# Performance work log

Hardware: AMD Instinct MI355X
Metric: run time of the kernel (lower is better)

Reference implementation:

```python
import jax, jax.numpy as jnp
from jax import lax
import numpy as np

D_MODEL = 1024
BATCH = 32
SEQ = 2048
DEPTH = 2
DEC_BATCH = 16
DEC_SEQ = 32
PAST_LEN = 4096

CHUNK = 64
PLE_DIM = 256
MLA_HEADS = 8
NOPE_DIM = 64
ROPE_DIM = 32
V_DIM = 64
Q_LORA = 384
KV_LORA = 256
ROPE_THETA = 10000.0
Q_BLOCK = 128
ATTN_SCALE = (NOPE_DIM + ROPE_DIM) ** -0.5
HG_HEADS = 4
HG_DK = 128
HG_DV = 128
HG_FDIM = HG_HEADS * HG_DK
HG_IDIM = HG_HEADS * HG_DV
HG_BLOCK = 16
N_GROUPS = 4
EXPERTS_PER_GROUP = 8
N_EXPERTS = N_GROUPS * EXPERTS_PER_GROUP
TOP_K = 2
D_EXPERT = 512
MOE_BLOCK = 128
DN_ALPHA = (2 * DEPTH) ** 0.25
DN_BETA = (8 * DEPTH) ** -0.25
EPS = 1e-6
SPLITS = (Q_LORA, KV_LORA, ROPE_DIM, HG_FDIM, HG_FDIM, HG_IDIM, HG_IDIM, D_MODEL, D_MODEL)
D_IN = Q_LORA + KV_LORA + ROPE_DIM + 2 * HG_FDIM + 2 * HG_IDIM + 2 * D_MODEL


def layernorm(x, g, b):
    xf = x.astype(jnp.float32)
    mu = xf.mean(-1, keepdims=True)
    var = jnp.square(xf - mu).mean(-1, keepdims=True)
    return ((xf - mu) * lax.rsqrt(var + EPS)).astype(x.dtype) * g + b


def rmsnorm(x, g):
    xf = x.astype(jnp.float32)
    return (xf * lax.rsqrt(jnp.square(xf).mean(-1, keepdims=True) + EPS)).astype(x.dtype) * g


def rope(x, pos):
    half = ROPE_DIM // 2
    inv = ROPE_THETA ** (-jnp.arange(half, dtype=jnp.float32) / half)
    ang = pos.astype(jnp.float32)[:, None] * inv[None, :]
    shape = (1, x.shape[1]) + (1,) * (x.ndim - 3) + (half,)
    c, s = jnp.cos(ang).reshape(shape), jnp.sin(ang).reshape(shape)
    xf = x.astype(jnp.float32)
    x1, x2 = xf[..., :half], xf[..., half:]
    return jnp.concatenate([x1 * c - x2 * s, x2 * c + x1 * s], axis=-1).astype(x.dtype)


def mla_prompt_attention(q_nope, q_rope, ckv, k_rope, w_uk, w_uv):
    B, S = ckv.shape[:2]
    k_nope = jnp.einsum('bsc,chn->bshn', ckv, w_uk)
    v = jnp.einsum('bsc,chv->bshv', ckv, w_uv)
    nqb = S // Q_BLOCK
    key_chunk = jnp.arange(S) // CHUNK

    def block(args):
        qn, qr, j = args
        s = jnp.einsum('bqhn,bkhn->bhqk', qn, k_nope) + jnp.einsum('bqhr,bkr->bhqk', qr, k_rope)
        s = s.astype(jnp.float32) * ATTN_SCALE
        q_chunk = (j * Q_BLOCK + jnp.arange(Q_BLOCK)) // CHUNK
        mask = key_chunk[None, :] <= q_chunk[:, None]
        p = jax.nn.softmax(jnp.where(mask, s, -jnp.inf), axis=-1).astype(v.dtype)
        return jnp.einsum('bhqk,bkhv->bqhv', p, v)

    qn_b = q_nope.reshape(B, nqb, Q_BLOCK, MLA_HEADS, NOPE_DIM).swapaxes(0, 1)
    qr_b = q_rope.reshape(B, nqb, Q_BLOCK, MLA_HEADS, ROPE_DIM).swapaxes(0, 1)
    out = lax.map(block, (qn_b, qr_b, jnp.arange(nqb)))
    return out.swapaxes(0, 1).reshape(B, S, MLA_HEADS * V_DIM)


def mla_sample_attention(q_nope, q_rope, ckv_all, krope_all, w_uk, w_uv):
    B, L = q_nope.shape[:2]
    q_lat = jnp.einsum('bqhn,chn->bqhc', q_nope, w_uk)
    s = jnp.einsum('bqhc,bkc->bhqk', q_lat, ckv_all) + jnp.einsum('bqhr,bkr->bhqk', q_rope, krope_all)
    p = jax.nn.softmax(s.astype(jnp.float32) * ATTN_SCALE, axis=-1).astype(ckv_all.dtype)
    lat = jnp.einsum('bhqk,bkc->bqhc', p, ckv_all)
    out = jnp.einsum('bqhc,chv->bqhv', lat, w_uv)
    return out.reshape(B, L, MLA_HEADS * V_DIM)


def hgrn2_lower_bounds(hg_lb):
    c = jnp.cumsum(jax.nn.softmax(hg_lb.astype(jnp.float32), axis=0), axis=0)
    return c - c[0:1]


def hgrn2_features(f_pre, q_pre, i_pre, lb):
    B, L, _ = f_pre.shape
    z = f_pre.astype(jnp.float32).reshape(B, L, HG_HEADS, HG_DK)
    lb = lb.reshape(HG_HEADS, HG_DK)
    log_f = jnp.logaddexp(jnp.log(lb), jnp.log1p(-lb) + jax.nn.log_sigmoid(z))
    k = (1.0 - lb) * jax.nn.sigmoid(-z)
    q = jax.nn.silu(q_pre.astype(jnp.float32)).reshape(B, L, HG_HEADS, HG_DK)
    v = i_pre.astype(jnp.float32).reshape(B, L, HG_HEADS, HG_DV)
    return q, k, v, log_f


def hgrn2_block(q, k, v, log_f, S0):
    L = q.shape[1]
    b = jnp.cumsum(log_f, axis=1)
    inter = jnp.einsum('blhk,bhkv->blhv', q * jnp.exp(b), S0)
    diff = b[:, :, None] - b[:, None, :]
    causal = (jnp.arange(L)[:, None] >= jnp.arange(L)[None, :])[None, :, :, None, None]
    decay = jnp.exp(jnp.where(causal, diff, -jnp.inf))
    A = jnp.einsum('bthk,btshk,bshk->bhts', q, decay, k)
    o = inter + jnp.einsum('bhts,bshv->bthv', A, v)
    b_end = b[:, -1]
    S = jnp.exp(b_end)[..., None] * S0 + jnp.einsum('bshk,bshv->bhkv', k * jnp.exp(b_end[:, None] - b), v)
    return o, S


def hgrn2_prompt(q, k, v, log_f):
    B, L = q.shape[:2]
    nb = L // HG_BLOCK

    def to_blocks(t):
        return t.reshape((B, nb, HG_BLOCK) + t.shape[2:]).swapaxes(0, 1)

    def step(S, blk):
        qb, kb, vb, fb = blk
        o, S = hgrn2_block(qb, kb, vb, fb, S)
        return S, o

    S0 = jnp.zeros((B, HG_HEADS, HG_DK, HG_DV), jnp.float32)
    S, o = lax.scan(step, S0, (to_blocks(q), to_blocks(k), to_blocks(v), to_blocks(log_f)))
    return o.swapaxes(0, 1).reshape(B, L, HG_HEADS, HG_DV), S


def moe_dispatch(xt, eidx, wts, w1, w3, w2):
    T, D = xt.shape
    A = T * TOP_K
    flat_e = eidx.reshape(A).astype(jnp.int32)
    flat_tok = jnp.repeat(jnp.arange(T, dtype=jnp.int32), TOP_K)
    flat_w = wts.reshape(A)
    order = jnp.argsort(flat_e)
    se, stok, sw = flat_e[order], flat_tok[order], flat_w[order]
    counts = jnp.zeros((N_EXPERTS,), jnp.int32).at[flat_e].add(1)
    start = jnp.cumsum(counts) - counts
    padded = (counts + MOE_BLOCK - 1) // MOE_BLOCK * MOE_BLOCK
    pend = jnp.cumsum(padded)
    pstart = pend - padded
    pos = pstart[se] + jnp.arange(A, dtype=jnp.int32) - start[se]
    n_blk = (A + N_EXPERTS * (MOE_BLOCK - 1) + MOE_BLOCK - 1) // MOE_BLOCK
    buf = jnp.zeros((n_blk * MOE_BLOCK, D), xt.dtype).at[pos].set(xt[stok])
    blk_e = jnp.searchsorted(pend, jnp.arange(n_blk, dtype=jnp.int32) * MOE_BLOCK, side='right')
    blk_e = jnp.minimum(blk_e, N_EXPERTS - 1)

    def expert_block(args):
        xb, e = args
        h = jax.nn.silu(xb @ w1[e]) * (xb @ w3[e])
        return h @ w2[e]

    out = lax.map(expert_block, (buf.reshape(n_blk, MOE_BLOCK, D), blk_e)).reshape(n_blk * MOE_BLOCK, D)
    return jnp.zeros((T, D), xt.dtype).at[stok].add(out[pos] * sw[:, None].astype(xt.dtype))


def hier_moe(x, w_rg, w_re, w1, w3, w2):
    B, L, D = x.shape
    xt = x.reshape(B * L, D)
    T = B * L
    g_prob = jax.nn.softmax((xt @ w_rg).astype(jnp.float32), axis=-1)
    g_top, g_idx = lax.top_k(g_prob, 1)
    e_logits = (xt @ w_re).astype(jnp.float32).reshape(T, N_GROUPS, EXPERTS_PER_GROUP)
    e_logits = jnp.take_along_axis(e_logits, g_idx[:, :, None], axis=1)[:, 0]
    e_top, e_idx = lax.top_k(jax.nn.softmax(e_logits, axis=-1), TOP_K)
    e_top = e_top / e_top.sum(-1, keepdims=True)
    wts = g_top * e_top
    eidx = g_idx * EXPERTS_PER_GROUP + e_idx
    return moe_dispatch(xt, eidx, wts, w1, w3, w2).reshape(B, L, D)


def trunk_layer(x, ple, pos, lp, lb, cache):
    B, L, _ = x.shape
    proj = x @ lp['w_in']
    cq, ckv, kr, f_pre, q_pre, i_pre, g_pre, ga, gb = jnp.split(proj, np.cumsum(SPLITS)[:-1].tolist(), axis=-1)
    q = (rmsnorm(cq, lp['q_norm']) @ lp['w_uq']).reshape(B, L, MLA_HEADS, NOPE_DIM + ROPE_DIM)
    q_nope, q_rope = q[..., :NOPE_DIM], rope(q[..., NOPE_DIM:], pos)
    ckv = rmsnorm(ckv, lp['kv_norm'])
    kr = rope(kr, pos)
    hq, hk, hv, hlogf = hgrn2_features(f_pre, q_pre, i_pre, lb)
    if cache is None:
        a = mla_prompt_attention(q_nope, q_rope, ckv, kr, lp['w_uk'], lp['w_uv'])
        o, S = hgrn2_prompt(hq, hk, hv, hlogf)
    else:
        ckv_all = jnp.concatenate([cache[0], ckv], axis=1)
        kr_all = jnp.concatenate([cache[1], kr], axis=1)
        a = mla_sample_attention(q_nope, q_rope, ckv_all, kr_all, lp['w_uk'], lp['w_uv'])
        o, S = hgrn2_block(hq, hk, hv, hlogf, cache[2].astype(jnp.float32))
    o = o * lax.rsqrt(jnp.square(o).mean(-1, keepdims=True) + EPS) * lp['hg_norm'].reshape(HG_HEADS, HG_DV).astype(jnp.float32)
    o = o * jax.nn.silu(g_pre.astype(jnp.float32)).reshape(B, L, HG_HEADS, HG_DV)
    o = o.reshape(B, L, HG_IDIM).astype(x.dtype)
    merged = jax.nn.sigmoid(ga) * (a @ lp['w_br_a']) + jax.nn.sigmoid(gb) * (o @ lp['w_br_b'])
    x = layernorm(DN_ALPHA * x + merged @ lp['w_out'], lp['ln1_g'], lp['ln1_b'])
    moe_out = hier_moe(x, lp['w_rg'], lp['w_re'], lp['w1'], lp['w3'], lp['w2'])
    ple_term = jax.nn.sigmoid(x @ lp['w_ple_gate']) * (ple @ lp['w_ple'])
    x = layernorm(DN_ALPHA * x + moe_out + ple_term, lp['ln2_g'], lp['ln2_b'])
    return x, ckv, kr, S.astype(x.dtype)


def setup_inputs(seed: int = 0) -> dict:
    key = jax.random.key(seed)
    ks = jax.random.split(key, 40)

    def nrm(k, shape, scale):
        return jax.random.normal(k, shape, jnp.float32) * scale

    col_scale = jnp.concatenate([
        jnp.ones((Q_LORA + KV_LORA + ROPE_DIM + 2 * HG_FDIM,), jnp.float32),
        jnp.full((HG_IDIM,), DN_BETA, jnp.float32),
        jnp.ones((HG_IDIM + 2 * D_MODEL,), jnp.float32)])
    return {
        'x_prompt': nrm(ks[0], (BATCH, SEQ, D_MODEL), 1.0),
# ... rest of the reference not shown
```

## Files before the change

### kernel.hip

```cpp
#include <hip/hip_runtime.h>
#include <hip/hip_cooperative_groups.h>
#include <stdint.h>
#include <stdio.h>
namespace cg = cooperative_groups;

#define DEVI __device__ __forceinline__
typedef unsigned short bf16_t;
typedef short bf16x8 __attribute__((ext_vector_type(8)));
typedef float f32x4 __attribute__((ext_vector_type(4)));
typedef float f32x16 __attribute__((ext_vector_type(16)));

constexpr int NTOK = 66048, TP = 65536, TS = 512;
constexpr int NCH = NTOK / 32;
constexpr int KPAD = 4160;
constexpr float DN_ALPHA = 1.4142135623730951f;
constexpr float EPS = 1e-6f;
constexpr float QSCALE = 0.10206207261596575f * 1.4426950408889634f;

constexpr size_t OUT_Y = 0;
constexpr size_t OUT_CKV_P = 67633152ull;
constexpr size_t OUT_KR_P = 101187584ull;
constexpr size_t OUT_ST_P = 105381888ull;
constexpr size_t OUT_CKV_S = 109576192ull;
constexpr size_t OUT_KR_S = 109838336ull;
// ... 36 lines not shown
constexpr size_t O_HO = O_KN + al(SZ_G);
constexpr size_t O_CCB = O_HO + al(SZ_G);
constexpr size_t WS_END = O_CCB + 16ull * 4096 * 256 * 2;
constexpr size_t O_VT = O_CQ;
constexpr size_t O_KNS = O_VT + al(SZ_VT);
constexpr size_t O_VTS = O_KNS + al(SZ_KNS);
constexpr size_t O_AO = O_VTS + al(SZ_VTS);
constexpr size_t O_MG = O_QB;
constexpr size_t O_PRE = O_G;
constexpr size_t O_WE = O_VTS;
constexpr size_t O_H = O_WE + al(SZ_WE);
constexpr size_t O_YM = O_H + al(SZ_H);
static_assert(O_AO + SZ_G <= O_KRB, "AO");
static_assert(O_AO >= O_VTS + SZ_VTS, "AO2");
static_assert(O_MG + SZ_XB <= O_KN, "MG");
static_assert(O_PRE + SZ_PRE <= O_WE, "PRE");
static_assert(O_YM + SZ_YM <= WS_END, "YM");
static_assert(WS_END <= (1ull << 30), "workspace");

struct Params { const float* in[31]; float* out_; unsigned char* ws_; };
typedef const __attribute__((address_space(4))) unsigned char* KAP;
#define PIN(i) (*(const float* const __attribute__((address_space(4)))*)(KA + 8 * (i)))

enum { I_XP = 0, I_XS, I_PP, I_PS, I_CCKV, I_CKR, I_ST, I_LN0G, I_LN0B, I_WIN, I_QN, I_WUQ, I_KVN, I_WUK, I_WUV, I_HGLB, I_HGN,
       I_WBRA, I_WBRB, I_WOUT, I_LN1G, I_LN1B, I_WRG, I_WRE, I_WE1, I_WE3, I_WE2, I_WPLE, I_WPG, I_LN2G, I_LN2B };

DEVI float bf2f(bf16_t h) { return __uint_as_float(((uint32_t)h) << 16); }
DEVI bf16_t f2bf(float f) { uint32_t u = __float_as_uint(f); u += 0x7fffu + ((u >> 16) & 1u); return (bf16_t)(u >> 16); }
typedef float f32x2_t __attribute__((ext_vector_type(2)));
typedef __bf16 bf16x2_t __attribute__((ext_vector_type(2)));
DEVI uint32_t pack2(float lo, float hi) { f32x2_t v = {lo, hi}; bf16x2_t b = __builtin_convertvector(v, bf16x2_t); return __builtin_bit_cast(uint32_t, b); }
DEVI float lo2f(uint32_t u) { return __uint_as_float(u << 16); }
DEVI float hi2f(uint32_t u) { return __uint_as_float(u & 0xffff0000u); }
DEVI float wave_sum(float v) {
#pragma unroll
  for (int o = 32; o; o >>= 1) v += __shfl_xor(v, o);
  return v;
}
DEVI float sigmoidf_(float x) { return 1.f / (1.f + __expf(-x)); }
DEVI float siluf_(float x) { return x / (1.f + __expf(-x)); }
DEVI f32x4 mfma16(bf16x8 a, bf16x8 b, f32x4 c) { return __builtin_amdgcn_mfma_f32_16x16x32_bf16(a, b, c, 0, 0, 0); }
DEVI f32x16 mfma32(bf16x8 a, bf16x8 b, f32x16 c) { return __builtin_amdgcn_mfma_f32_32x32x16_bf16(a, b, c, 0, 0, 0); }
DEVI bf16x8 mk8(uint32_t a, uint32_t b, uint32_t c, uint32_t d) { uint4 u = make_uint4(a, b, c, d); return *(bf16x8*)&u; }
DEVI bf16x8 mk8(uint2 lo, uint2 hi) { uint4 u = make_uint4(lo.x, lo.y, hi.x, hi.y); return *(bf16x8*)&u; }

constexpr int SMEM_GEMM = 2 * 2 * 128 * 72 * 2;
constexpr int SMEM_TOTAL = SMEM_GEMM + 2048;

template <bool SWAP, class RP>
DEVI void gemm_main(const int TIDX, const int BIDX, const int GDIM, f32x4 (&acc)[4][4], RP rowoff, const bf16_t* __restrict__ Bt, int ldb, int K, unsigned char* smem) {
  const int tid = TIDX;
  const int lane = tid & 63, w = tid >> 6, wr = w >> 1, wc = w & 1, li = lane & 15, lg = lane >> 4;
  const unsigned char* abase = rowoff.base;
  const unsigned char* bbase = (const unsigned char*)Bt;
  const uint32_t schunk = (uint32_t)((lane & 7) ^ (((lane >> 4) + 4 * (w & 1)) & 7)) * 16u;
  uint32_t ao0, ao1, ao2, ao3;
  const int rsub = w * 8 + (lane >> 3);
  ao0 = rowoff(rsub) + schunk; ao1 = rowoff(rsub + 32) + schunk; ao2 = rowoff(rsub + 64) + schunk; ao3 = rowoff(rsub + 96) + schunk;
  const uint32_t bo = (uint32_t)(rsub * ldb) * 2u + schunk, bstep = (uint32_t)(32 * ldb) * 2u;
  unsigned char* sbase = smem + w * 1024;
#define GM_STAGE(kt_, buf_)                                                                                                       \
  {                                                                                                                              \
    unsigned char* da_ = sbase + (buf_) * 32768;                                                                                 \
    unsigned char* db_ = da_ + 16384;                                                                                            \
    const uint32_t ko_ = (uint32_t)(kt_) * 128u;                                                                                 \
    __builtin_amdgcn_global_load_lds((const unsigned*)(abase + ao0 + ko_), (unsigned*)(da_), 16, 0, 0);                         \
    __builtin_amdgcn_global_load_lds((const unsigned*)(abase + ao1 + ko_), (unsigned*)(da_ + 4096), 16, 0, 0);                  \
    __builtin_amdgcn_global_load_lds((const unsigned*)(abase + ao2 + ko_), (unsigned*)(da_ + 8192), 16, 0, 0);                  \
    __builtin_amdgcn_global_load_lds((const unsigned*)(abase + ao3 + ko_), (unsigned*)(da_ + 12288), 16, 0, 0);                 \
    __builtin_amdgcn_global_load_lds((const unsigned*)(bbase + bo + ko_), (unsigned*)(db_), 16, 0, 0);                          \
// ... 131 lines not shown
  }
}
DEVI int pos_index(int row) { return row < TP ? (row & 2047) : 2048 + ((row - TP) & 31); }

DEVI void phase_prep(const int TIDX, const int BIDX, const int GDIM, KAP KA, unsigned char* WSB, float* OUTB, unsigned char* smem) {
  float* tile = (float*)smem;
  bf16_t* WS = (bf16_t*)(WSB + O_WS);
  const int tid = TIDX, gtid = BIDX * 256 + tid, gsz = GDIM * 256;
  if (gtid < 512) ((int*)(WSB + O_CNT))[gtid] = 0;
  if (gtid < 512) ((uint32_t*)(WSB + O_XB + (size_t)NTOK * 2048))[gtid] = 0u;
  for (int i = gtid; i < 2080 * 16; i += gsz) {
    const int pi = i >> 4, k = i & 15;
    const int pos = pi < 2048 ? pi : 4096 + (pi - 2048);
    const float inv = exp2f(-(float)k * (13.287712379549449f / 16.f));
    const float ang = (float)pos * inv;
    double rev = (double)ang * 0.15915494309189535;
    rev -= __builtin_rint(rev);
    const float fr = (float)rev;
    float2 cs = make_float2(__builtin_amdgcn_cosf(fr), __builtin_amdgcn_sinf(fr));
    ((float2*)(WSB + O_ROPE))[i] = cs;
  }
  for (int i = gtid; i < 2 * 36 * 1024; i += gsz) {
    const int l = i / (36 * 1024), r = i % (36 * 1024), c = r >> 10, k = r & 1023;
    float v = c < 4 ? PIN(I_WRG)[((size_t)l * 1024 + k) * 4 + c] : PIN(I_WRE)[((size_t)l * 1024 + k) * 32 + (c - 4)];
    ((float*)(WSB + O_WR))[i] = v;
  }
  for (int i = gtid; i < 2 * 16 * 4096 * 8; i += gsz) {
    const int e = i * 4, lb = e / (4096 * 32), r = e % (4096 * 32);
    const float4 v = *(const float4*)(PIN(I_CKR) + (size_t)e);
    *(uint2*)((bf16_t*)(WSB + O_KRS) + (size_t)lb * KPAD * 32 + r) = make_uint2(pack2(v.x, v.y), pack2(v.z, v.w));
  }
  {
    const int lane = tid & 63, wid = BIDX * 4 + (tid >> 6), nw = GDIM * 4;
    for (int row = wid; row < NTOK; row += nw) {
      const float* src = row < TP ? PIN(I_XP) + (size_t)row * 1024 : PIN(I_XS) + (size_t)(row - TP) * 1024;
      float4 v[4];
#pragma unroll
      for (int j = 0; j < 4; ++j) v[j] = *(const float4*)(src + j * 256 + lane * 4);
      ln_inplace(v, PIN(I_LN0G), PIN(I_LN0B), lane);
      store_row(v, OUTB + (size_t)row * 1024, (bf16_t*)(WSB + O_XB) + (size_t)row * 1024, lane);
    }
  }
  for (int l = 0; l < 2; ++l) {
    bf16_t* W = WS + (size_t)l * WO_END;
    run_transpose(TIDX, BIDX, GDIM, PIN(I_WIN) + (size_t)l * 1024 * 4768, 4768, 1024, 2816, W + WO_IN, 1, nullptr, tile);
    run_transpose(TIDX, BIDX, GDIM, PIN(I_WIN) + (size_t)l * 1024 * 4768, 4768, 1024, 2048, W + WO_G, 2, nullptr, tile);
    run_transpose(TIDX, BIDX, GDIM, PIN(I_WUQ) + (size_t)l * 384 * 768, 768, 384, 768, W + WO_UQ, 3, PIN(I_QN) + l * 384, tile);
    run_transpose(TIDX, BIDX, GDIM, PIN(I_WUK) + (size_t)l * 256 * 512, 512, 256, 512, W + WO_KV, 0, nullptr, tile);
    run_transpose(TIDX, BIDX, GDIM, PIN(I_WUV) + (size_t)l * 256 * 512, 512, 256, 512, W + WO_KV + 512 * 256, 0, nullptr, tile);
    run_transpose(TIDX, BIDX, GDIM, PIN(I_WBRA) + (size_t)l * 512 * 1024, 1024, 512, 1024, W + WO_BRA, 0, nullptr, tile);
    run_transpose(TIDX, BIDX, GDIM, PIN(I_WBRB) + (size_t)l * 512 * 1024, 1024, 512, 1024, W + WO_BRB, 0, nullptr, tile);
    run_transpose(TIDX, BIDX, GDIM, PIN(I_WOUT) + (size_t)l * 1024 * 1024, 1024, 1024, 1024, W + WO_OUT, 0, nullptr, tile);
    run_transpose(TIDX, BIDX, GDIM, PIN(I_WPG) + (size_t)l * 1024 * 1024, 1024, 1024, 1024, W + WO_PG, 0, nullptr, tile);
    run_transpose(TIDX, BIDX, GDIM, PIN(I_WPLE) + (size_t)l * 256 * 1024, 1024, 256, 1024, W + WO_PLE, 0, nullptr, tile);
  }
}

DEVI void phase_p1(const int TIDX, const int BIDX, const int GDIM, KAP KA, unsigned char* WSB, float* OUTB, int l, unsigned char* smem) {
  const bf16_t* XB = (const bf16_t*)(WSB + O_XB);
  const bf16_t* W = (const bf16_t*)(WSB + O_WS) + (size_t)l * WO_END + WO_IN;
  bf16_t* CQ = (bf16_t*)(WSB + O_CQ);
  float* CKR = (float*)(WSB + O_CKR);
  bf16_t* FQ = (bf16_t*)(WSB + O_FQ);
  bf16_t* VT2 = (bf16_t*)(WSB + O_VT2);
  bf16_t* G = (bf16_t*)(WSB + O_G);
  for (int item = (BIDX & 7) * (GDIM >> 3) + (BIDX >> 3); item < 516 * 22; item += GDIM) {
    const int mt = item / 22, nt = item % 22, m0 = mt * 128;
    f32x4 acc[4][4];
    zero_acc(acc);
    RowLin rp{(const unsigned char*)(XB + (size_t)m0 * 1024), 2048};
    if (nt >= 14 && nt < 18) {
      gemm_main<false>(TIDX, BIDX, GDIM, acc, rp, W + (size_t)nt * 128 * 1024, 1024, 1024, smem);
      const int h = nt - 14, lane = TIDX & 63, w = TIDX >> 6;
// ... 140 lines not shown
        }
#pragma unroll
        for (int j = 0; j < 8; ++j) pk[j] = pack2(bt[2 * j], bt[2 * j + 1]);
        if (half == 0) EBp[(size_t)cid * 128 + k] = __expf(bend);
        uint4* dst = (uint4*)(KHT + ((size_t)cid * 128 + k) * 32 + half * 16);
        dst[0] = make_uint4(pk[0], pk[1], pk[2], pk[3]);
        dst[1] = make_uint4(pk[4], pk[5], pk[6], pk[7]);
      }
      __syncthreads();
      if (tid < 64) {
        const int c = lane & 31, hh = lane >> 5;
        f32x16 am;
        const float zf = zero_f();
#pragma unroll
        for (int r = 0; r < 16; ++r) am[r] = zf;
#pragma unroll
        for (int st = 0; st < 8; ++st) {
          const bf16x8 a = *(const bf16x8*)(sQ + c * 136 + st * 16 + hh * 8);
          const bf16x8 bb = *(const bf16x8*)(sK + c * 136 + st * 16 + hh * 8);
          am = mfma32(a, bb, am);
        }
#pragma unroll
        for (int r = 0; r < 16; ++r) {
          const int t = (r & 3) + 8 * (r >> 2) + 4 * hh;
          AM[((size_t)cid * 32 + t) * 32 + c] = f2bf(c <= t ? am[r] : 0.f);
        }
      }
      __syncthreads();
    }
  }
  {
    const float* src = PIN(I_CCKV) + (size_t)l * 16 * 4096 * 256;
    bf16_t* CCB = (bf16_t*)(WSB + O_CCB);
    for (size_t i = (size_t)BIDX * 256 + tid; i < 16ull * 4096 * 64; i += (size_t)GDIM * 256) {
      const float4 v = *(const float4*)(src + i * 4);
      *(uint2*)(CCB + i * 4) = make_uint2(pack2(v.x, v.y), pack2(v.z, v.w));
    }
  }
  {
    const float* CKR = (const float*)(WSB + O_CKR);
    bf16_t* CKVN = (bf16_t*)(WSB + O_CKVN);
    bf16_t* KRB = (bf16_t*)(WSB + O_KRB);
    bf16_t* KRS = (bf16_t*)(WSB + O_KRS) + (size_t)l * 16 * KPAD * 32;
    const float* kvn = PIN(I_KVN) + l * 256;
    const int wid = BIDX * 4 + (tid >> 6), nw = GDIM * 4;
    for (int row = wid; row < NTOK; row += nw) {
      const float* src = CKR + (size_t)row * 288;
      const float4 v = *(const float4*)(src + lane * 4);
      float ss = wave_sum(v.x * v.x + v.y * v.y + v.z * v.z + v.w * v.w);
      const float rs = rsqrtf(ss * (1.f / 256.f) + EPS);
      const float4 g = *(const float4*)(kvn + lane * 4);
      const float4 o = make_float4(v.x * rs * g.x, v.y * rs * g.y, v.z * rs * g.z, v.w * rs * g.w);
      float* oc = row < TP ? OUTB + OUT_CKV_P + ((size_t)l * TP + row) * 256 : OUTB + OUT_CKV_S + ((size_t)l * TS + (row - TP)) * 256;
      *(float4*)(oc + lane * 4) = o;
      *(uint2*)(CKVN + (size_t)row * 256 + lane * 4) = make_uint2(pack2(o.x, o.y), pack2(o.z, o.w));
      if (lane < 16) {
        const float x1 = src[256 + lane], x2 = src[272 + lane];
        const float2 cs = ROPE[(size_t)pos_index(row) * 16 + lane];
        const float o1 = x1 * cs.x - x2 * cs.y, o2 = x2 * cs.x + x1 * cs.y;
        float* ok = row < TP ? OUTB + OUT_KR_P + ((size_t)l * TP + row) * 32 : OUTB + OUT_KR_S + ((size_t)l * TS + (row - TP)) * 32;
        ok[lane] = o1;
        ok[16 + lane] = o2;
        bf16_t* kb = row < TP ? KRB + (size_t)row * 32 : KRS + ((size_t)((row - TP) >> 5) * KPAD + 4096 + ((row - TP) & 31)) * 32;
        kb[lane] = f2bf(o1);
        kb[16 + lane] = f2bf(o2);
      }
    }
  }
}

DEVI void phase_p3(const int TIDX, const int BIDX, const int GDIM, KAP KA, unsigned char* WSB, float* OUTB, int l, unsigned char* smem) {
  const bf16_t* W = (const bf16_t*)(WSB + O_WS) + (size_t)l * WO_END + WO_KV;
  const bf16_t* CKVN = (const bf16_t*)(WSB + O_CKVN);
  bf16_t* KN = (bf16_t*)(WSB + O_KN);
  bf16_t* VT = (bf16_t*)(WSB + O_VT);
  bf16_t* KNS = (bf16_t*)(WSB + O_KNS);
  bf16_t* VTS = (bf16_t*)(WSB + O_VTS);
  const bf16_t* cache = (const bf16_t*)(WSB + O_CCB);
  for (int i = BIDX * 256 + TIDX; i < 16 * 8 * 64 * 4; i += GDIM * 256) {
    const uint32_t z = __float_as_uint(zero_f());
    *(uint4*)(VTS + (size_t)(i >> 2) * KPAD + 4128 + (i & 3) * 8) = make_uint4(z, z, z, z);
  }
  for (int item = (BIDX & 7) * (GDIM >> 3) + (BIDX >> 3); item < (516 + 512) * 8; item += GDIM) {
    const int mt = item >> 3, nt = item & 7;
    const bool is_cache = mt >= 516;
    const int m0 = is_cache ? (mt - 516) * 128 : mt * 128;
    f32x4 acc[4][4];
    zero_acc(acc);
    bf16_t* kdst; bf16_t* vdst; size_t ldv; int key0;
    if (is_cache) { const int b = m0 >> 12; key0 = m0 & 4095; kdst = KNS + ((size_t)b * KPAD + key0) * 512; vdst = VTS + (size_t)b * 8 * 64 * KPAD; ldv = KPAD; }
    else if (m0 >= TP) { kdst = nullptr; vdst = nullptr; ldv = KPAD; key0 = 0; }
    else { const int b = m0 >> 11; key0 = m0 & 2047; kdst = KN + (size_t)m0 * 512; vdst = VT + (size_t)b * 8 * 64 * 2048; ldv = 2048; }
    if (nt < 4) {
      if (is_cache) { RowLin rp{(const unsigned char*)(cache + (size_t)m0 * 256), 512}; gemm_main<true>(TIDX, BIDX, GDIM, acc, rp, W + (size_t)nt * 128 * 256, 256, 256, smem); }
      else { RowLin rp{(const unsigned char*)(CKVN + (size_t)m0 * 256), 512}; gemm_main<true>(TIDX, BIDX, GDIM, acc, rp, W + (size_t)nt * 128 * 256, 256, 256, smem); }
      EPI_SWAP_BEGIN(0, nt * 128)
        const f32x4 a = acc[mi][ni];
        bf16_t* d;
// ... 357 lines not shown
    f32x4 acc[4][4];
    zero_acc(acc);
    RowLin rp{(const unsigned char*)(MG + (size_t)m0 * 1024), 2048};
    gemm_main<true>(TIDX, BIDX, GDIM, acc, rp, W + (size_t)n0 * 1024, 1024, 1024, smem);
    EPI_SWAP_BEGIN(m0, n0)
      const f32x4 x = *(const f32x4*)(OUTB + (size_t)row * 1024 + col);
      *(f32x4*)(PRE + (size_t)row * 1024 + col) = x * DN_ALPHA + acc[mi][ni];
    EPI_END
  }
}

DEVI void phase_p7(const int TIDX, const int BIDX, const int GDIM, KAP KA, unsigned char* WSB, float* OUTB, int l, unsigned char* smem) {
  const int tid = TIDX, lane = tid & 63;
  {
    const float* PRE = (const float*)(WSB + O_PRE);
    bf16_t* XB = (bf16_t*)(WSB + O_XB);
    const float* WR = (const float*)(WSB + O_WR) + (size_t)l * 36 * 1024;
    int* cnt = (int*)(WSB + O_CNT) + l * 32;
    int* ltok = (int*)(WSB + O_LTOK);
    float* lw = (float*)(WSB + O_LW);
    const float* g1 = PIN(I_LN1G) + l * 1024; const float* b1 = PIN(I_LN1B) + l * 1024;
    const int wid = BIDX * 4 + (tid >> 6), nw = GDIM * 4;
    for (int r4 = wid; r4 < NTOK / 4; r4 += nw) {
      float4 v[4][4];
#pragma unroll
      for (int t = 0; t < 4; ++t) {
        const size_t row = (size_t)r4 * 4 + t;
#pragma unroll
        for (int j = 0; j < 4; ++j) v[t][j] = *(const float4*)(PRE + row * 1024 + j * 256 + lane * 4);
        ln_inplace(v[t], g1, b1, lane);
        store_row(v[t], OUTB + row * 1024, XB + row * 1024, lane);
      }
      float mine[4] = {0.f, 0.f, 0.f, 0.f};
      for (int c = 0; c < 36; ++c) {
        float4 wv[4];
#pragma unroll
        for (int j = 0; j < 4; ++j) wv[j] = *(const float4*)(WR + c * 1024 + j * 256 + lane * 4);
#pragma unroll
        for (int t = 0; t < 4; ++t) {
          float s = 0.f;
#pragma unroll
          for (int j = 0; j < 4; ++j) s += v[t][j].x * wv[j].x + v[t][j].y * wv[j].y + v[t][j].z * wv[j].z + v[t][j].w * wv[j].w;
          s = wave_sum(s);
          if (lane == c) mine[t] = s;
        }
      }
#pragma unroll
      for (int t = 0; t < 4; ++t) {
        const int tok = r4 * 4 + t;
        float gl[4];
#pragma unroll
        for (int j = 0; j < 4; ++j) gl[j] = __shfl(mine[t], j);
        int gi = 0; float gm = gl[0];
#pragma unroll
        for (int j = 1; j < 4; ++j) if (gl[j] > gm) { gm = gl[j]; gi = j; }
        float gs = 0.f;
#pragma unroll
        for (int j = 0; j < 4; ++j) gs += expf(gl[j] - gm);
        const float gtop = 1.f / gs;
        float el[8];
#pragma unroll
        for (int j = 0; j < 8; ++j) el[j] = __shfl(mine[t], 4 + gi * 8 + j);
        float em = el[0];
#pragma unroll
        for (int j = 1; j < 8; ++j) em = fmaxf(em, el[j]);
        float pe[8], es = 0.f;
#pragma unroll
        for (int j = 0; j < 8; ++j) { pe[j] = expf(el[j] - em); es += pe[j]; }
#pragma unroll
        for (int j = 0; j < 8; ++j) pe[j] = pe[j] / es;
        int i1 = 0; float p1 = pe[0];
#pragma unroll
        for (int j = 1; j < 8; ++j) if (pe[j] > p1) { p1 = pe[j]; i1 = j; }
        int i2 = -1; float p2 = -1.f;
#pragma unroll
        for (int j = 0; j < 8; ++j) if (j != i1 && pe[j] > p2) { p2 = pe[j]; i2 = j; }
        const float den = p1 + p2;
        if (lane == 0) {
          const int e1 = gi * 8 + i1, e2 = gi * 8 + i2;
          const int s1 = atomicAdd(cnt + e1, 1);
          ltok[(size_t)e1 * NTOK + s1] = tok * 2;
          lw[(size_t)e1 * NTOK + s1] = gtop * (p1 / den);
          const int s2 = atomicAdd(cnt + e2, 1);
          ltok[(size_t)e2 * NTOK + s2] = tok * 2 + 1;
          lw[(size_t)e2 * NTOK + s2] = gtop * (p2 / den);
        }
      }
    }
  }
  {
    bf16_t* PLEB = (bf16_t*)(WSB + O_YM);
    const float* pp = PIN(I_PP) + (size_t)l * TP * 256;
    const float* ps = PIN(I_PS) + (size_t)l * TS * 256;
    for (size_t i = (size_t)BIDX * 256 + tid; i < (size_t)NTOK * 64; i += (size_t)GDIM * 256) {
      const size_t e = i * 4;
      const float4 v = e < (size_t)TP * 256 ? *(const float4*)(pp + e) : *(const float4*)(ps + (e - (size_t)TP * 256));
      *(uint2*)(PLEB + e) = make_uint2(pack2(v.x, v.y), pack2(v.z, v.w));
    }
  }
  {
    float* tile = (float*)smem;
    bf16_t* WE = (bf16_t*)(WSB + O_WE);
    CMap cm{0};
    for (int t = BIDX; t < 96 * 128; t += GDIM) {
      const int mat = t >> 7, tt = t & 127, kind = mat >> 5, e = mat & 31;
      const float* src = PIN(kind == 0 ? I_WE1 : (kind == 1 ? I_WE3 : I_WE2)) + ((size_t)l * 32 + e) * 524288;
      bf16_t* dst = WE + ((size_t)kind * 32 + e) * 524288;
      if (kind < 2) transpose_tile(TIDX, BIDX, GDIM, src, 512, 1024, dst, (tt & 15) * 64, (tt >> 4) * 64, cm, nullptr, tile);
      else transpose_tile(TIDX, BIDX, GDIM, src, 1024, 512, dst, (tt & 7) * 64, (tt >> 3) * 64, cm, nullptr, tile);
    }
  }
}

DEVI int moe_table(const int TIDX, const int BIDX, const int GDIM, KAP KA, unsigned char* WSB, float* OUTB, int l, int* tstart  ) {
  if (TIDX == 0) {
    const int* cnt = (const int*)(WSB + O_CNT) + l * 32;
    int acc = 0;
    for (int e = 0; e < 32; ++e) { tstart[e] = acc; acc += (cnt[e] + 127) >> 7; }
    tstart[32] = acc;
  }
  __syncthreads();
  return tstart[32];
}
DEVI int moe_find(const int* tstart, int mt) {
  int e = 0;
  for (int i = 1; i < 32; ++i) if (mt >= tstart[i]) e = i;
  return e;
}
struct RowGather {
  const unsigned char* base; const int* ltok; int pos0; int cnt;
// ... 64 lines not shown
  int* tstart = (int*)(smem + SMEM_GEMM + 1024 + 64);
  const int NT = moe_table(TIDX, BIDX, GDIM, KA, WSB, OUTB, l, tstart);
  const bf16_t* WE = (const bf16_t*)(WSB + O_WE) + 64ull * 524288;
  const bf16_t* H = (const bf16_t*)(WSB + O_H);
  bf16_t* YM = (bf16_t*)(WSB + O_YM);
  const int* cnt = (const int*)(WSB + O_CNT) + l * 32;
  const int* ltok = (const int*)(WSB + O_LTOK);
  const float* lw = (const float*)(WSB + O_LW);
  for (int item = (BIDX & 7) * (GDIM >> 3) + (BIDX >> 3); item < NT * 8; item += GDIM) {
    const int mt = item >> 3, nt = item & 7, e = moe_find(tstart, mt), lt = mt - tstart[e], ce = cnt[e];
    f32x4 acc[4][4];
    zero_acc(acc);
    RowLin rp{(const unsigned char*)(H + (size_t)mt * 128 * 512), 1024};
    gemm_main<true>(TIDX, BIDX, GDIM, acc, rp, WE + ((size_t)e * 1024 + nt * 128) * 512, 512, 512, smem);
    EPI_SWAP_BEGIN(0, nt * 128)
      const int pos = lt * 128 + row;
      if (pos < ce) {
        const int tk = ltok[(size_t)e * NTOK + pos];
        const float wt = lw[(size_t)e * NTOK + pos];
        const f32x4 a = acc[mi][ni] * wt;
        *(uint2*)(YM + (size_t)tk * 1024 + col) = make_uint2(pack2(a[0], a[1]), pack2(a[2], a[3]));
      }
    EPI_END
  }
}

DEVI void phase_p10(const int TIDX, const int BIDX, const int GDIM, KAP KA, unsigned char* WSB, float* OUTB, int l) {
  const int tid = TIDX, lane = tid & 63;
  const float* PRE = (const float*)(WSB + O_PRE);
  const bf16_t* YM = (const bf16_t*)(WSB + O_YM);
  bf16_t* XB = (bf16_t*)(WSB + O_XB);
  const float* g2 = PIN(I_LN2G) + l * 1024; const float* b2 = PIN(I_LN2B) + l * 1024;
  const int wid = BIDX * 4 + (tid >> 6), nw = GDIM * 4;
  for (int row = wid; row < NTOK; row += nw) {
    float4 v[4];
#pragma unroll
    for (int j = 0; j < 4; ++j) {
      v[j] = *(const float4*)(PRE + (size_t)row * 1024 + j * 256 + lane * 4);
      const uint2 y0 = *(const uint2*)(YM + (size_t)row * 2048 + j * 256 + lane * 4);
      const uint2 y1 = *(const uint2*)(YM + (size_t)row * 2048 + 1024 + j * 256 + lane * 4);
      v[j].x += lo2f(y0.x) + lo2f(y1.x); v[j].y += hi2f(y0.x) + hi2f(y1.x);
      v[j].z += lo2f(y0.y) + lo2f(y1.y); v[j].w += hi2f(y0.y) + hi2f(y1.y);
    }
    ln_inplace(v, g2, b2, lane);
    if (l == 0) store_row(v, OUTB + (size_t)row * 1024, XB + (size_t)row * 1024, lane);
    else {
#pragma unroll
      for (int j = 0; j < 4; ++j) *(float4*)(OUTB + (size_t)row * 1024 + j * 256 + lane * 4) = v[j];
    }
  }
}

DEVI void* launder_ptr(const void* q) {
  uint32_t lo = (uint32_t)(uintptr_t)q, hi = (uint32_t)((uintptr_t)q >> 32);
  asm volatile("" : "+v"(lo), "+v"(hi));
  lo = __builtin_amdgcn_readfirstlane(lo);
  hi = __builtin_amdgcn_readfirstlane(hi);
  return (void*)(((uintptr_t)hi << 32) | lo);
}
DEVI void grid_barrier(const int TIDX, unsigned* bar, unsigned target) {
  __syncthreads();
  if (TIDX == 0) {
    __threadfence();
    __hip_atomic_fetch_add(bar, 1u, __ATOMIC_RELAXED, __HIP_MEMORY_SCOPE_AGENT);
    unsigned spins = 0;
    while (__hip_atomic_load(bar, __ATOMIC_RELAXED, __HIP_MEMORY_SCOPE_AGENT) < target) {
      __builtin_amdgcn_s_sleep(2);
      if (++spins > (1u << 27)) break;
    }
    __threadfence();
  }
  __syncthreads();
}
__global__ void __launch_bounds__(256, 2) mega(Params p, int ph0, int ph1) {
  __shared__ __attribute__((aligned(16))) unsigned char smem[SMEM_TOTAL];
  const int wave_in_block = __builtin_amdgcn_readfirstlane((int)(__builtin_amdgcn_workitem_id_x() >> 6));
  for (int ph = ph0; ph < ph1; ++ph) {
    int wv_ = wave_in_block;
    asm volatile("" : "+s"(wv_));
    int TIDX = wv_ * 64 + (int)__lane_id();
    asm volatile("" : "+v"(TIDX));
    int BIDX = __builtin_amdgcn_workgroup_id_x(), GDIM = (int)gridDim.x;
    asm volatile("" : "+s"(BIDX), "+s"(GDIM));
    KAP KA;
    {
      uintptr_t q = (uintptr_t)__builtin_amdgcn_kernarg_segment_ptr();
      uint32_t lo = (uint32_t)q, hi = (uint32_t)(q >> 32);
      asm volatile("" : "+s"(lo), "+s"(hi));
      KA = (KAP)(((uintptr_t)hi << 32) | lo);
    }
    float* OUTB = (float*)PIN(31);
    unsigned char* WSB = (unsigned char*)PIN(32);
#ifndef PHSEL
#define PHSEL -1
#endif
    if (ph == 0) { if (PHSEL < 0 || PHSEL == 10) phase_prep(TIDX, BIDX, GDIM, KA, WSB, OUTB, smem); }
    else {
      const int l = (ph - 1) / 10, s = (ph - 1) % 10;
      switch (s) {
        case 0: if (PHSEL < 0 || PHSEL == 0) phase_p1(TIDX, BIDX, GDIM, KA, WSB, OUTB, l, smem); break;
        case 1: if (PHSEL < 0 || PHSEL == 1) phase_p2(TIDX, BIDX, GDIM, KA, WSB, OUTB, l, smem); break;
        case 2: if (PHSEL < 0 || PHSEL == 2) phase_p3(TIDX, BIDX, GDIM, KA, WSB, OUTB, l, smem); break;
        case 3: if (PHSEL < 0 || PHSEL == 3) phase_p4(TIDX, BIDX, GDIM, KA, WSB, OUTB, l, smem); break;
        case 4: if (PHSEL < 0 || PHSEL == 4) phase_p5(TIDX, BIDX, GDIM, KA, WSB, OUTB, l, smem); break;
        case 5: if (PHSEL < 0 || PHSEL == 5) phase_p6(TIDX, BIDX, GDIM, KA, WSB, OUTB, l, smem); break;
        case 6: if (PHSEL < 0 || PHSEL == 6) phase_p7(TIDX, BIDX, GDIM, KA, WSB, OUTB, l, smem); break;
        case 7: if (PHSEL < 0 || PHSEL == 7) phase_p8(TIDX, BIDX, GDIM, KA, WSB, OUTB, l, smem); break;
        case 8: if (PHSEL < 0 || PHSEL == 8) phase_p9(TIDX, BIDX, GDIM, KA, WSB, OUTB, l, smem); break;
        default: if (PHSEL < 0 || PHSEL == 9) phase_p10(TIDX, BIDX, GDIM, KA, WSB, OUTB, l); break;
      }
    }
#ifdef PROBE_DUP
    if (ph > 0 && (ph - 1) % 10 == PROBE_DUP) {
      cg::this_grid().sync();
      const int l = (ph - 1) / 10;
      switch (PROBE_DUP) {
        case 0: phase_p1(TIDX, BIDX, GDIM, KA, WSB, OUTB, l, smem); break;
        case 1: phase_p2(TIDX, BIDX, GDIM, KA, WSB, OUTB, l, smem); break;
        case 2: phase_p3(TIDX, BIDX, GDIM, KA, WSB, OUTB, l, smem); break;
        case 3: phase_p4(TIDX, BIDX, GDIM, KA, WSB, OUTB, l, smem, 1); break;
        case 4: phase_p5(TIDX, BIDX, GDIM, KA, WSB, OUTB, l, smem); break;
        case 5: phase_p6(TIDX, BIDX, GDIM, KA, WSB, OUTB, l, smem); break;
        case 7: phase_p8(TIDX, BIDX, GDIM, KA, WSB, OUTB, l, smem); break;
        case 8: phase_p9(TIDX, BIDX, GDIM, KA, WSB, OUTB, l, smem); break;
        case 9: phase_p10(TIDX, BIDX, GDIM, KA, WSB, OUTB, l); break;
        default: break;
      }
    }
#endif
    if (ph + 1 < ph1) {
      if (ph == ph0) cg::this_grid().sync();
      else grid_barrier(TIDX, (unsigned*)(WSB + O_CNT + 2048), (unsigned)(ph - ph0) * (unsigned)GDIM);
    }
  }
}

#ifndef MK_MULTI
#define MK_MULTI 0
#endif

extern "C" void kernel_launch(void* const* d_in, const int* in_sizes, int n_in, void* d_out, int out_size, void* d_ws, size_t ws_size,
                              hipStream_t stream) {
  static int grid_blocks = 0;
  if (!grid_blocks) {
    int dev = 0, cus = 0, per_cu = 0;
    hipGetDevice(&dev);
    hipDeviceGetAttribute(&cus, hipDeviceAttributeMultiprocessorCount, dev);
    hipOccupancyMaxActiveBlocksPerMultiprocessor(&per_cu, mega, 256, 0);
    if (per_cu > 2) per_cu = 2;
    if (per_cu < 1) per_cu = 1;
    grid_blocks = cus * per_cu;
  }
  Params p{};
  for (int i = 0; i < 31; ++i) p.in[i] = (const float*)d_in[i];
  p.out_ = (float*)d_out;
  p.ws_ = (unsigned char*)d_ws;
  if (ws_size < WS_END) fprintf(stderr, "workspace too small: %zu < %zu\n", ws_size, (size_t)WS_END);
#if MK_MULTI
  for (int ph = 0; ph < 21; ++ph) mega<<<dim3(grid_blocks), dim3(256), 0, stream>>>(p, ph, ph + 1);
#else
  (void)hipMemsetAsync((unsigned char*)d_ws + O_CNT + 2048, 0, 256, stream);
  int ph0 = 0, ph1 = 21;
  void* args[] = {&p, &ph0, &ph1};
  hipError_t e = hipLaunchCooperativeKernel((void*)mega, dim3(grid_blocks), dim3(256), args, 0, stream);
  if (e != hipSuccess) fprintf(stderr, "cooperative launch failed: %s (grid %d)\n", hipGetErrorString(e), grid_blocks);
#endif
}
```

Before: 10.22 ms.

## Batch row loads, use DPP wave reductions, and add hierarchical grid barrier

Several unrelated micro-optimisations go in together. Wave sums now use DPP row ops plus readlane instead of shfl_xor. The LayerNorm, cache-conversion, ckv-norm and PLE-conversion loops now issue 2–4 rows' loads before any compute, to raise memory-level parallelism. The grid barrier becomes two-level, with 8 sub-counters feeding one global counter and a shorter sleep, to cut atomic contention. The hierarchical barrier assumes GDIM is divisible by 8 and the larger memset covers the new counters; batching raises register pressure.

```diff
diff --git a/kernel.hip b/kernel.hip
--- a/kernel.hip
+++ b/kernel.hip
@@ -92,10 +92,24 @@
 DEVI uint32_t pack2(float lo, float hi) { f32x2_t v = {lo, hi}; bf16x2_t b = __builtin_convertvector(v, bf16x2_t); return __builtin_bit_cast(uint32_t, b); }
 DEVI float lo2f(uint32_t u) { return __uint_as_float(u << 16); }
 DEVI float hi2f(uint32_t u) { return __uint_as_float(u & 0xffff0000u); }
+DEVI float dpp_add_(float v, const int ctrl_sel) {
+  const int iv = __float_as_int(v);
+  int o;
+  if (ctrl_sel == 0) o = __builtin_amdgcn_update_dpp(0, iv, 0xB1, 0xf, 0xf, true);
+  else if (ctrl_sel == 1) o = __builtin_amdgcn_update_dpp(0, iv, 0x4E, 0xf, 0xf, true);
+  else if (ctrl_sel == 2) o = __builtin_amdgcn_update_dpp(0, iv, 0x141, 0xf, 0xf, true);
+  else o = __builtin_amdgcn_update_dpp(0, iv, 0x140, 0xf, 0xf, true);
+  return v + __int_as_float(o);
+}
 DEVI float wave_sum(float v) {
-#pragma unroll
-  for (int o = 32; o; o >>= 1) v += __shfl_xor(v, o);
-  return v;
+  v = dpp_add_(v, 0);
+  v = dpp_add_(v, 1);
+  v = dpp_add_(v, 2);
+  v = dpp_add_(v, 3);
+  const int iv = __float_as_int(v);
+  const float r0 = __int_as_float(__builtin_amdgcn_readlane(iv, 0)), r1 = __int_as_float(__builtin_amdgcn_readlane(iv, 16));
+  const float r2 = __int_as_float(__builtin_amdgcn_readlane(iv, 32)), r3 = __int_as_float(__builtin_amdgcn_readlane(iv, 48));
+  return (r0 + r1) + (r2 + r3);
 }
 DEVI float sigmoidf_(float x) { return 1.f / (1.f + __expf(-x)); }
 DEVI float siluf_(float x) { return x / (1.f + __expf(-x)); }
@@ -293,13 +307,23 @@
   }
   {
     const int lane = tid & 63, wid = BIDX * 4 + (tid >> 6), nw = GDIM * 4;
-    for (int row = wid; row < NTOK; row += nw) {
-      const float* src = row < TP ? PIN(I_XP) + (size_t)row * 1024 : PIN(I_XS) + (size_t)(row - TP) * 1024;
-      float4 v[4];
-#pragma unroll
-      for (int j = 0; j < 4; ++j) v[j] = *(const float4*)(src + j * 256 + lane * 4);
-      ln_inplace(v, PIN(I_LN0G), PIN(I_LN0B), lane);
-      store_row(v, OUTB + (size_t)row * 1024, (bf16_t*)(WSB + O_XB) + (size_t)row * 1024, lane);
+    for (int row = wid; row < NTOK; row += 2 * nw) {
+      const bool hb = row + nw < NTOK;
+      const int rws[2] = {row, hb ? row + nw : row};
+      float4 v[2][4];
+#pragma unroll
+      for (int k = 0; k < 2; ++k) {
+        const float* src = rws[k] < TP ? PIN(I_XP) + (size_t)rws[k] * 1024 : PIN(I_XS) + (size_t)(rws[k] - TP) * 1024;
+#pragma unroll
+        for (int j = 0; j < 4; ++j) v[k][j] = *(const float4*)(src + j * 256 + lane * 4);
+      }
+#pragma unroll
+      for (int k = 0; k < 2; ++k) {
+        if (k == 0 || hb) {
+          ln_inplace(v[k], PIN(I_LN0G), PIN(I_LN0B), lane);
+          store_row(v[k], OUTB + (size_t)rws[k] * 1024, (bf16_t*)(WSB + O_XB) + (size_t)rws[k] * 1024, lane);
+        }
+      }
     }
   }
   for (int l = 0; l < 2; ++l) {
@@ -506,9 +530,13 @@
   {
     const float* src = PIN(I_CCKV) + (size_t)l * 16 * 4096 * 256;
     bf16_t* CCB = (bf16_t*)(WSB + O_CCB);
-    for (size_t i = (size_t)BIDX * 256 + tid; i < 16ull * 4096 * 64; i += (size_t)GDIM * 256) {
-      const float4 v = *(const float4*)(src + i * 4);
-      *(uint2*)(CCB + i * 4) = make_uint2(pack2(v.x, v.y), pack2(v.z, v.w));
+    const size_t str_ = (size_t)GDIM * 256;
+    for (size_t i = (size_t)BIDX * 256 + tid; i < 16ull * 4096 * 64; i += 4 * str_) {
+      float4 v4[4];
+#pragma unroll
+      for (int k = 0; k < 4; ++k) { const size_t ii = i + k * str_ < 16ull * 4096 * 64 ? i + k * str_ : i; v4[k] = *(const float4*)(src + ii * 4); }
+#pragma unroll
+      for (int k = 0; k < 4; ++k) if (i + k * str_ < 16ull * 4096 * 64) *(uint2*)(CCB + (i + k * str_) * 4) = make_uint2(pack2(v4[k].x, v4[k].y), pack2(v4[k].z, v4[k].w));
     }
   }
   {
@@ -518,26 +546,39 @@
     bf16_t* KRS = (bf16_t*)(WSB + O_KRS) + (size_t)l * 16 * KPAD * 32;
     const float* kvn = PIN(I_KVN) + l * 256;
     const int wid = BIDX * 4 + (tid >> 6), nw = GDIM * 4;
-    for (int row = wid; row < NTOK; row += nw) {
-      const float* src = CKR + (size_t)row * 288;
-      const float4 v = *(const float4*)(src + lane * 4);
-      float ss = wave_sum(v.x * v.x + v.y * v.y + v.z * v.z + v.w * v.w);
-      const float rs = rsqrtf(ss * (1.f / 256.f) + EPS);
-      const float4 g = *(const float4*)(kvn + lane * 4);
-      const float4 o = make_float4(v.x * rs * g.x, v.y * rs * g.y, v.z * rs * g.z, v.w * rs * g.w);
-      float* oc = row < TP ? OUTB + OUT_CKV_P + ((size_t)l * TP + row) * 256 : OUTB + OUT_CKV_S + ((size_t)l * TS + (row - TP)) * 256;
-      *(float4*)(oc + lane * 4) = o;
-      *(uint2*)(CKVN + (size_t)row * 256 + lane * 4) = make_uint2(pack2(o.x, o.y), pack2(o.z, o.w));
-      if (lane < 16) {
-        const float x1 = src[256 + lane], x2 = src[272 + lane];
-        const float2 cs = ROPE[(size_t)pos_index(row) * 16 + lane];
-        const float o1 = x1 * cs.x - x2 * cs.y, o2 = x2 * cs.x + x1 * cs.y;
-        float* ok = row < TP ? OUTB + OUT_KR_P + ((size_t)l * TP + row) * 32 : OUTB + OUT_KR_S + ((size_t)l * TS + (row - TP)) * 32;
-        ok[lane] = o1;
-        ok[16 + lane] = o2;
-        bf16_t* kb = row < TP ? KRB + (size_t)row * 32 : KRS + ((size_t)((row - TP) >> 5) * KPAD + 4096 + ((row - TP) & 31)) * 32;
-        kb[lane] = f2bf(o1);
-        kb[16 + lane] = f2bf(o2);
+    const float4 g = *(const float4*)(kvn + lane * 4);
+    for (int row0 = wid; row0 < NTOK; row0 += 4 * nw) {
+      int rws[4]; bool ok4[4];
+      float4 v[4]; float x1[4], x2[4]; float2 cs[4];
+#pragma unroll
+      for (int k = 0; k < 4; ++k) {
+        ok4[k] = row0 + k * nw < NTOK;
+        rws[k] = ok4[k] ? row0 + k * nw : row0;
+        const float* src = CKR + (size_t)rws[k] * 288;
+        v[k] = *(const float4*)(src + lane * 4);
+        x1[k] = src[256 + (lane & 15)]; x2[k] = src[272 + (lane & 15)];
+        cs[k] = ROPE[(size_t)pos_index(rws[k]) * 16 + (lane & 15)];
+      }
+#pragma unroll
+      for (int k = 0; k < 4; ++k) {
+        if (ok4[k]) {
+          const int row = rws[k];
+          float ss = wave_sum(v[k].x * v[k].x + v[k].y * v[k].y + v[k].z * v[k].z + v[k].w * v[k].w);
+          const float rs = rsqrtf(ss * (1.f / 256.f) + EPS);
+          const float4 o = make_float4(v[k].x * rs * g.x, v[k].y * rs * g.y, v[k].z * rs * g.z, v[k].w * rs * g.w);
+          float* oc = row < TP ? OUTB + OUT_CKV_P + ((size_t)l * TP + row) * 256 : OUTB + OUT_CKV_S + ((size_t)l * TS + (row - TP)) * 256;
+          *(float4*)(oc + lane * 4) = o;
+          *(uint2*)(CKVN + (size_t)row * 256 + lane * 4) = make_uint2(pack2(o.x, o.y), pack2(o.z, o.w));
+          if (lane < 16) {
+            const float o1 = x1[k] * cs[k].x - x2[k] * cs[k].y, o2 = x2[k] * cs[k].x + x1[k] * cs[k].y;
+            float* okp = row < TP ? OUTB + OUT_KR_P + ((size_t)l * TP + row) * 32 : OUTB + OUT_KR_S + ((size_t)l * TS + (row - TP)) * 32;
+            okp[lane] = o1;
+            okp[16 + lane] = o2;
+            bf16_t* kb = row < TP ? KRB + (size_t)row * 32 : KRS + ((size_t)((row - TP) >> 5) * KPAD + 4096 + ((row - TP) & 31)) * 32;
+            kb[lane] = f2bf(o1);
+            kb[16 + lane] = f2bf(o2);
+          }
+        }
       }
     }
   }
@@ -961,6 +1002,7 @@
         store_row(v[t], OUTB + row * 1024, XB + row * 1024, lane);
       }
       float mine[4] = {0.f, 0.f, 0.f, 0.f};
+#pragma unroll 4
       for (int c = 0; c < 36; ++c) {
         float4 wv[4];
 #pragma unroll
@@ -1021,10 +1063,17 @@
     bf16_t* PLEB = (bf16_t*)(WSB + O_YM);
     const float* pp = PIN(I_PP) + (size_t)l * TP * 256;
     const float* ps = PIN(I_PS) + (size_t)l * TS * 256;
-    for (size_t i = (size_t)BIDX * 256 + tid; i < (size_t)NTOK * 64; i += (size_t)GDIM * 256) {
-      const size_t e = i * 4;
-      const float4 v = e < (size_t)TP * 256 ? *(const float4*)(pp + e) : *(const float4*)(ps + (e - (size_t)TP * 256));
-      *(uint2*)(PLEB + e) = make_uint2(pack2(v.x, v.y), pack2(v.z, v.w));
+    const size_t tot_ = (size_t)NTOK * 64, str_ = (size_t)GDIM * 256;
+    for (size_t i = (size_t)BIDX * 256 + tid; i < tot_; i += 4 * str_) {
+      float4 v4[4];
+#pragma unroll
+      for (int k = 0; k < 4; ++k) {
+        const size_t ii = i + k * str_ < tot_ ? i + k * str_ : i, e = ii * 4;
+        v4[k] = e < (size_t)TP * 256 ? *(const float4*)(pp + e) : *(const float4*)(ps + (e - (size_t)TP * 256));
+      }
+#pragma unroll
+      for (int k = 0; k < 4; ++k)
+        if (i + k * str_ < tot_) *(uint2*)(PLEB + (i + k * str_) * 4) = make_uint2(pack2(v4[k].x, v4[k].y), pack2(v4[k].z, v4[k].w));
     }
   }
   {
@@ -1155,21 +1204,35 @@
   bf16_t* XB = (bf16_t*)(WSB + O_XB);
   const float* g2 = PIN(I_LN2G) + l * 1024; const float* b2 = PIN(I_LN2B) + l * 1024;
   const int wid = BIDX * 4 + (tid >> 6), nw = GDIM * 4;
-  for (int row = wid; row < NTOK; row += nw) {
-    float4 v[4];
-#pragma unroll
-    for (int j = 0; j < 4; ++j) {
-      v[j] = *(const float4*)(PRE + (size_t)row * 1024 + j * 256 + lane * 4);
-      const uint2 y0 = *(const uint2*)(YM + (size_t)row * 2048 + j * 256 + lane * 4);
-      const uint2 y1 = *(const uint2*)(YM + (size_t)row * 2048 + 1024 + j * 256 + lane * 4);
-      v[j].x += lo2f(y0.x) + lo2f(y1.x); v[j].y += hi2f(y0.x) + hi2f(y1.x);
-      v[j].z += lo2f(y0.y) + lo2f(y1.y); v[j].w += hi2f(y0.y) + hi2f(y1.y);
-    }
-    ln_inplace(v, g2, b2, lane);
-    if (l == 0) store_row(v, OUTB + (size_t)row * 1024, XB + (size_t)row * 1024, lane);
-    else {
-#pragma unroll
-      for (int j = 0; j < 4; ++j) *(float4*)(OUTB + (size_t)row * 1024 + j * 256 + lane * 4) = v[j];
+  for (int row = wid; row < NTOK; row += 2 * nw) {
+    const bool hb = row + nw < NTOK;
+    const int rws[2] = {row, hb ? row + nw : row};
+    float4 v[2][4];
+    uint2 y0[2][4], y1[2][4];
+#pragma unroll
+    for (int k = 0; k < 2; ++k)
+#pragma unroll
+      for (int j = 0; j < 4; ++j) {
+        v[k][j] = *(const float4*)(PRE + (size_t)rws[k] * 1024 + j * 256 + lane * 4);
+        y0[k][j] = *(const uint2*)(YM + (size_t)rws[k] * 2048 + j * 256 + lane * 4);
+        y1[k][j] = *(const uint2*)(YM + (size_t)rws[k] * 2048 + 1024 + j * 256 + lane * 4);
+      }
+#pragma unroll
+    for (int k = 0; k < 2; ++k) {
+      if (k == 0 || hb) {
+#pragma unroll
+        for (int j = 0; j < 4; ++j) {
+          v[k][j].x += lo2f(y0[k][j].x) + lo2f(y1[k][j].x); v[k][j].y += hi2f(y0[k][j].x) + hi2f(y1[k][j].x);
+          v[k][j].z += lo2f(y0[k][j].y) + lo2f(y1[k][j].y); v[k][j].w += hi2f(y0[k][j].y) + hi2f(y1[k][j].y);
+        }
+        ln_inplace(v[k], g2, b2, lane);
+        const size_t r = (size_t)rws[k];
+        if (l == 0) store_row(v[k], OUTB + r * 1024, XB + r * 1024, lane);
+        else {
+#pragma unroll
+          for (int j = 0; j < 4; ++j) *(float4*)(OUTB + r * 1024 + j * 256 + lane * 4) = v[k][j];
+        }
+      }
     }
   }
 }
@@ -1181,14 +1244,19 @@
   hi = __builtin_amdgcn_readfirstlane(hi);
   return (void*)(((uintptr_t)hi << 32) | lo);
 }
-DEVI void grid_barrier(const int TIDX, unsigned* bar, unsigned target) {
+DEVI void grid_barrier(const int TIDX, const int BIDX, const int GDIM, unsigned* bar, unsigned k) {
   __syncthreads();
   if (TIDX == 0) {
     __threadfence();
-    __hip_atomic_fetch_add(bar, 1u, __ATOMIC_RELAXED, __HIP_MEMORY_SCOPE_AGENT);
+    const unsigned g = (unsigned)BIDX & 7u, gs = (unsigned)GDIM >> 3;
+    const unsigned old = __hip_atomic_fetch_add(bar + 32 * (1 + g), 1u, __ATOMIC_RELAXED, __HIP_MEMORY_SCOPE_AGENT);
+    if (old + 1u == gs * k) {
+      __threadfence();
+      __hip_atomic_fetch_add(bar, 1u, __ATOMIC_RELAXED, __HIP_MEMORY_SCOPE_AGENT);
+    }
     unsigned spins = 0;
-    while (__hip_atomic_load(bar, __ATOMIC_RELAXED, __HIP_MEMORY_SCOPE_AGENT) < target) {
-      __builtin_amdgcn_s_sleep(2);
+    while (__hip_atomic_load(bar, __ATOMIC_RELAXED, __HIP_MEMORY_SCOPE_AGENT) < 8u * k) {
+      __builtin_amdgcn_s_sleep(1);
       if (++spins > (1u << 27)) break;
     }
     __threadfence();
@@ -1253,7 +1321,7 @@
 #endif
     if (ph + 1 < ph1) {
       if (ph == ph0) cg::this_grid().sync();
-      else grid_barrier(TIDX, (unsigned*)(WSB + O_CNT + 2048), (unsigned)(ph - ph0) * (unsigned)GDIM);
+      else grid_barrier(TIDX, BIDX, GDIM, (unsigned*)(WSB + O_CNT + 2048), (unsigned)(ph - ph0));
     }
   }
 }
@@ -1282,7 +1350,7 @@
 #if MK_MULTI
   for (int ph = 0; ph < 21; ++ph) mega<<<dim3(grid_blocks), dim3(256), 0, stream>>>(p, ph, ph + 1);
 #else
-  (void)hipMemsetAsync((unsigned char*)d_ws + O_CNT + 2048, 0, 256, stream);
+  (void)hipMemsetAsync((unsigned char*)d_ws + O_CNT + 2048, 0, 2048, stream);
   int ph0 = 0, ph1 = 21;
   void* args[] = {&p, &ph0, &ph1};
   hipError_t e = hipLaunchCooperativeKernel((void*)mega, dim3(grid_blocks), dim3(256), args, 0, stream);
```

Result: faster. 9.624 ms (-5.9%).
